# Optimization experiments

Measured on AMD Instinct MI355X. Metric: run time of the kernel, lower is better.

The kernel has to match this reference:

```python
"""Hybrid chunk-causal streaming-encoder layer (DEPTH layers, post-norm DeepNorm, adaLN conditioning).

Inputs:
  x (BATCH, SEQ, D_MODEL) float32 residual stream; c (BATCH, D_MODEL) float32 conditioning vector;
  per-layer parameters stacked on a leading DEPTH axis.
Output: (BATCH, SEQ, D_MODEL).

Per layer:
  token-mixing sub-layer: h = adaLN(LN(x), c); ONE combined input projection whose columns are partitioned into
    [diff-attn q | k | v | gMLP u | gMLP v]; head group B = differential attention (8 heads, NoPE, block-causal
    chunk mask, swept over 128-query blocks); head group A = chunked gMLP spatial gating (8 channel groups, 128x128
    position-mixing matrix per group, chunk-causal mask inside each 128 block); outputs concatenated -> ONE output
    projection; x <- LN(alpha*x + gate*mix).
  channel sub-layer: squared-ReLU MLP on adaLN(LN(x), c); x <- LN(alpha*x + gate*mlp).
"""
import math
import jax, jax.numpy as jnp
from jax import lax

D_MODEL = 2048
BATCH = 4
SEQ = 4096
DEPTH = 1

CHUNK = 64
MIX_WIDTH = D_MODEL
ATTN_WIDTH = MIX_WIDTH // 2
GMLP_WIDTH = MIX_WIDTH - ATTN_WIDTH
DIFF_HEAD_DIM = 64
DIFF_HEADS = ATTN_WIDTH // (2 * DIFF_HEAD_DIM)
Q_BLOCK = 128
GMLP_BLOCK = 128
GMLP_GROUPS = 8
GMLP_GROUP_DIM = GMLP_WIDTH // GMLP_GROUPS
IN_WIDTH = 3 * ATTN_WIDTH + 2 * GMLP_WIDTH
D_FF = 4 * D_MODEL
N_MOD = 6
DEEPNORM_ALPHA = (2.0 * DEPTH) ** 0.25
DEEPNORM_BETA = (8.0 * DEPTH) ** -0.25
LN_EPS = 1e-5


def _ln(x):
    """Parameter-free LayerNorm over the last axis, float32 statistics."""
    xf = x.astype(jnp.float32)
    mu = jnp.mean(xf, axis=-1, keepdims=True)
    var = jnp.mean(jnp.square(xf - mu), axis=-1, keepdims=True)
    return (xf - mu) * lax.rsqrt(var + LN_EPS)


def _rms(x):
    xf = x.astype(jnp.float32)
    return xf * lax.rsqrt(jnp.mean(jnp.square(xf), axis=-1, keepdims=True) + LN_EPS)


def diff_attention(q, k, v, lam, subln_g, lambda_init):
    """Differential attention, NoPE, block-causal chunk mask.
    q, k: (B, S, H, 2, Dh); v: (B, S, H, 2*Dh); lam: scalar. Returns (B, S, H*2*Dh)."""
    b, s, h, _, dh = q.shape
    nblk = s // Q_BLOCK
    scale = dh ** -0.5
    kf = k.astype(jnp.float32)
    vf = v.astype(jnp.float32)
    k_chunk = jnp.arange(s) // CHUNK
    qb = q.astype(jnp.float32).reshape(b, nblk, Q_BLOCK, h, 2, dh).transpose(1, 0, 2, 3, 4, 5)
    neg = jnp.finfo(jnp.float32).min

    def one_block(args):
        q_blk, i = args
        q_chunk = (i * Q_BLOCK + jnp.arange(Q_BLOCK)) // CHUNK
        mask = k_chunk[None, :] <= q_chunk[:, None]
        sc = jnp.einsum('bqhcd,bkhcd->bhcqk', q_blk, kf) * scale
        p = jax.nn.softmax(jnp.where(mask, sc, neg), axis=-1)
        w = p[:, :, 0] - lam * p[:, :, 1]
        return jnp.einsum('bhqk,bkhe->bqhe', w, vf)

    out = lax.map(one_block, (qb, jnp.arange(nblk)))
    out = out.transpose(1, 0, 2, 3, 4).reshape(b, s, h, 2 * dh)
    out = _rms(out) * subln_g * (1.0 - lambda_init)
    return out.reshape(b, s, h * 2 * dh)


def gmlp_spatial_gate(u, vg, ln_g, ln_b, ws, bs):
    """Chunked gMLP spatial gating: u * (W_s v + b) within 128-position blocks.
    u, vg: (B, S, G, dg); ln_g, ln_b: (G, dg); ws: (G, T, T); bs: (G, T). Returns (B, S, G*dg)."""
    b, s, g, dg = u.shape
    nb = s // GMLP_BLOCK
    vn = _ln(vg) * ln_g + ln_b
    vb = vn.reshape(b, nb, GMLP_BLOCK, g, dg)
    pos = jnp.arange(GMLP_BLOCK)
    mask = (pos[:, None] // CHUNK) >= (pos[None, :] // CHUNK)
    wm = jnp.where(mask[None], ws.astype(jnp.float32), 0.0)
    mixed = jnp.einsum('gts,bnsgd->bntgd', wm, vb) + bs.T.astype(jnp.float32)[None, None, :, :, None]
    return (u.astype(jnp.float32) * mixed.reshape(b, s, g, dg)).reshape(b, s, g * dg)


def setup_inputs(seed: int = 0) -> dict:
    key = jax.random.key(seed)
    ks = jax.random.split(key, 24)
    f32 = jnp.float32
    n = lambda k, shape, s: jax.random.normal(k, shape, f32) * s
    L = DEPTH
    return {
        "x": jax.random.normal(ks[0], (BATCH, SEQ, D_MODEL), f32),
        "c": jax.random.normal(ks[1], (BATCH, D_MODEL), f32),
        "w_ada": n(ks[2], (L, D_MODEL, N_MOD * D_MODEL), 0.1 * D_MODEL ** -0.5),
        "b_ada": n(ks[3], (L, N_MOD * D_MODEL), 0.01),
        "w_in": n(ks[4], (L, D_MODEL, IN_WIDTH), D_MODEL ** -0.5),
        "lambda_q1": n(ks[5], (L, DIFF_HEAD_DIM), 0.1),
        "lambda_k1": n(ks[6], (L, DIFF_HEAD_DIM), 0.1),
        "lambda_q2": n(ks[7], (L, DIFF_HEAD_DIM), 0.1),
        "lambda_k2": n(ks[8], (L, DIFF_HEAD_DIM), 0.1),
        "subln_g": 1.0 + n(ks[9], (L, 2 * DIFF_HEAD_DIM), 0.02),
        "gmlp_ln_g": 1.0 + n(ks[10], (L, GMLP_GROUPS, GMLP_GROUP_DIM), 0.02),
        "gmlp_ln_b": n(ks[11], (L, GMLP_GROUPS, GMLP_GROUP_DIM), 0.02),
        "gmlp_ws": n(ks[12], (L, GMLP_GROUPS, GMLP_BLOCK, GMLP_BLOCK), GMLP_BLOCK ** -0.5),
        "gmlp_bs": 1.0 + n(ks[13], (L, GMLP_GROUPS, GMLP_BLOCK), 0.02),
        "w_out": n(ks[14], (L, MIX_WIDTH, D_MODEL), DEEPNORM_BETA * MIX_WIDTH ** -0.5),
        "ln1_g": 1.0 + n(ks[15], (L, D_MODEL), 0.02),
        "ln1_b": n(ks[16], (L, D_MODEL), 0.02),
        "w_ff1": n(ks[17], (L, D_MODEL, D_FF), D_MODEL ** -0.5),
        "w_ff2": n(ks[18], (L, D_FF, D_MODEL), DEEPNORM_BETA * D_FF ** -0.5),
        "ln2_g": 1.0 + n(ks[19], (L, D_MODEL), 0.02),
        "ln2_b": n(ks[20], (L, D_MODEL), 0.02),
    }


def reference(x, c, w_ada, b_ada, w_in, lambda_q1, lambda_k1, lambda_q2, lambda_k2, subln_g,
              gmlp_ln_g, gmlp_ln_b, gmlp_ws, gmlp_bs, w_out, ln1_g, ln1_b, w_ff1, w_ff2, ln2_g, ln2_b):
    b, s, d = x.shape
    out_dtype = x.dtype
    h_stream = x.astype(jnp.float32)
    c_act = jax.nn.silu(c.astype(jnp.float32))
    for l in range(DEPTH):
        mod = (c_act @ w_ada[l] + b_ada[l]).reshape(b, N_MOD, d)
        sh1, sc1, g1, sh2, sc2, g2 = [mod[:, i][:, None, :] for i in range(N_MOD)]

        a_in = _ln(h_stream) * (1.0 + sc1) + sh1
        proj = a_in @ w_in[l]
        q, k, v, u, vg = jnp.split(proj, [ATTN_WIDTH, 2 * ATTN_WIDTH, 3 * ATTN_WIDTH,
                                          3 * ATTN_WIDTH + GMLP_WIDTH], axis=-1)
        q = q.reshape(b, s, DIFF_HEADS, 2, DIFF_HEAD_DIM)
        k = k.reshape(b, s, DIFF_HEADS, 2, DIFF_HEAD_DIM)
        v = v.reshape(b, s, DIFF_HEADS, 2 * DIFF_HEAD_DIM)
        lambda_init = 0.8 - 0.6 * math.exp(-0.3 * l)
        lam = (jnp.exp(jnp.sum(lambda_q1[l] * lambda_k1[l]))
               - jnp.exp(jnp.sum(lambda_q2[l] * lambda_k2[l])) + lambda_init)
        attn_out = diff_attention(q, k, v, lam, subln_g[l], lambda_init)

        u = jax.nn.gelu(u).reshape(b, s, GMLP_GROUPS, GMLP_GROUP_DIM)
        vg = jax.nn.gelu(vg).reshape(b, s, GMLP_GROUPS, GMLP_GROUP_DIM)
        gmlp_out = gmlp_spatial_gate(u, vg, gmlp_ln_g[l], gmlp_ln_b[l], gmlp_ws[l], gmlp_bs[l])

        mix = jnp.concatenate([attn_out, gmlp_out], axis=-1) @ w_out[l]
        h_stream = _ln(DEEPNORM_ALPHA * h_stream + (1.0 + g1) * mix) * ln1_g[l] + ln1_b[l]

        m_in = _ln(h_stream) * (1.0 + sc2) + sh2
        ff = jnp.square(jax.nn.relu(m_in @ w_ff1[l])) @ w_ff2[l]
        h_stream = _ln(DEEPNORM_ALPHA * h_stream + (1.0 + g2) * ff) * ln2_g[l] + ln2_b[l]
    return h_stream.astype(out_dtype)
```

## Files before the change

kernel.hip:

```cpp
#include <hip/hip_runtime.h>
#include <hip/hip_bf16.h>
#include <cstdio>
#include <cstdint>
#include <cmath>
__device__ __forceinline__ int fresh_tid() { int t = threadIdx.x; asm volatile("" : "+v"(t)); return t; }
namespace pg8 {
#define PG8_LAS __attribute__((address_space(3)))
typedef unsigned short bf16_t;
typedef short bf16x8 __attribute__((ext_vector_type(8)));
typedef float f32x4 __attribute__((ext_vector_type(4)));
typedef unsigned u32x4 __attribute__((ext_vector_type(4)));
constexpr int BM = 256, BK = 64, HALF = 128, HTB = HALF * BK * 2  , STAGE_BYTES = 8 * HTB, NXCD = 8, WGM = 8;

__host__ __device__ __forceinline__ int lds_byte(int r, int c) { const int st = (r >> 4) * 2 + (c >> 5), rr = r & 15, cc = c & 31, ob = rr * 64 + cc * 2; return st * 1024 + (ob ^ (((ob >> 9) & 1) << 5)); }
__host__ __device__ __forceinline__ void stage_rc(int b, int& R, int& C) { const int st = b / 1024, sb = b % 1024, swz = sb ^ (((sb >> 9) & 1) << 5); R = (st >> 1) * 16 + swz / 64; C = (st & 1) * 32 + (swz % 64) / 2; }
__host__ __device__ __forceinline__ int perm32(int rho) { const int n = rho >> 4, i = rho & 15; return 8 * (i >> 2) + 4 * n + (i & 3); }

struct Unit { int pm, pn; };
struct Gemm { const bf16_t* A; const bf16_t* Bt; int M, N, K; };

struct StaticOrder {
    int nM, nN, nwg, G, c;
    __host__ __device__ void init(int M, int N, int G_, int c_) { nM = M / BM; nN = N / BM; nwg = nM * nN; G = G_; c = c_; }
    __host__ __device__ bool next(int i, Unit& u) const {
// ... 175 lines not shown
            PG8_WAIT_V(8); PG8_WAIT_L(0); PG8_BAR; PG8_MMA(1, 0, At, B0); PG8_MMA(1, 1, At, B1); PG8_BAR; PG8_SCHED;
            PG8_LDB(B0, 1, 0); PG8_LDB(B1, 1, 1); PG8_SCHED; PG8_LDA(At, 1, 0); PG8_STAGE(PG8_SA(0, 1), a2 + hstep, voffA);
            PG8_WAIT_V(8); PG8_WAIT_L(0); PG8_BAR; PG8_MMA(0, 0, At, B0); PG8_MMA(0, 1, At, B1); PG8_BAR; PG8_SCHED;
            PG8_LDA(At, 1, 1); PG8_STAGE(PG8_SB(1, 0), b3, voffB); PG8_STAGE(PG8_SB(1, 1), b3 + hstep, voffB); PG8_STAGE(PG8_SA(1, 0), a3, voffA);
            PG8_WAIT_V(8); PG8_WAIT_L(0); PG8_BAR; PG8_MMA(1, 0, At, B0); PG8_MMA(1, 1, At, B1); PG8_BAR; PG8_SCHED;
            } else {
            PG8_LDB(B0, 0, 0); PG8_SCHED; PG8_LDA(At, 0, 0); PG8_STAGE(PG8_SA(1, 1), a1 + hstep, voffA);
            PG8_WAIT_L(8); PG8_BAR; PG8_WAIT_L(0); PG8_MMA(0, 0, At, B0); PG8_BAR; PG8_SCHED;
            PG8_LDB(B1, 0, 1); PG8_STAGE(PG8_SB(0, 0), b2, voffB);
            PG8_BAR; PG8_WAIT_L(0); PG8_MMA(0, 1, At, B1); PG8_BAR;
            PG8_LDA(At, 0, 1); PG8_STAGE(PG8_SA(0, 0), a2, voffA);
            PG8_BAR; PG8_WAIT_L(0); PG8_MMA(1, 0, At, B0); PG8_BAR; PG8_SCHED;
            PG8_STAGE(PG8_SB(0, 1), b2 + hstep, voffB);
            PG8_WAIT_V(6); PG8_BAR; PG8_MMA(1, 1, At, B1); PG8_BAR;
            PG8_LDB(B0, 1, 0); PG8_SCHED; PG8_LDA(At, 1, 0); PG8_STAGE(PG8_SA(0, 1), a2 + hstep, voffA);
            PG8_WAIT_L(8); PG8_BAR; PG8_WAIT_L(0); PG8_MMA(0, 0, At, B0); PG8_BAR; PG8_SCHED;
            PG8_LDB(B1, 1, 1); PG8_STAGE(PG8_SB(1, 0), b3, voffB);
            PG8_BAR; PG8_WAIT_L(0); PG8_MMA(0, 1, At, B1); PG8_BAR;
            PG8_LDA(At, 1, 1); PG8_STAGE(PG8_SA(1, 0), a3, voffA);
            PG8_BAR; PG8_WAIT_L(0); PG8_MMA(1, 0, At, B0); PG8_BAR; PG8_SCHED;
            PG8_STAGE(PG8_SB(1, 1), b3 + hstep, voffB);
            PG8_WAIT_V(6); PG8_BAR; PG8_MMA(1, 1, At, B1); PG8_BAR;
            }
        }
        if constexpr (ALIGN_EPI) { if (wr == 0) PG8_BAR; }
        if constexpr (!Epi::AFTER_DRAIN) { E(acc, cur, wr, wc, fr, fq); S.done(cur); }
        if (!has_next) break;
#pragma unroll
        for (int a = 0; a < 2; ++a)
#pragma unroll
            for (int b = 0; b < 2; ++b)
#pragma unroll
                for (int m = 0; m < 4; ++m)
#pragma unroll
                    for (int n = 0; n < 2; ++n) acc[a][b][m][n] = (f32x4){0.f, 0.f, 0.f, 0.f};
        cur = nxt; cA = nA; cB = nB; ++ui;
        if constexpr (ALIGN_EPI) { if (wr == 1) PG8_BAR; }
    }
    PG8_WAIT_V(0);
    if constexpr (!ALIGN_EPI) { if (wr == 0) PG8_BAR; }
    PG8_BAR;
    if constexpr (Epi::AFTER_DRAIN) { E.fused(acc, cur, wr, wc, fr, fq, lds, wid, lane); S.done(cur); }
#undef PG8_SA
#undef PG8_SB
#undef PG8_STAGE
#undef PG8_LDA
#undef PG8_LDB
#undef PG8_MMA
#undef PG8_WAIT_V
#undef PG8_WAIT_L
#undef PG8_BAR
#undef PG8_SCHED
}
}

#define LAS __attribute__((address_space(3)))
#define GAS __attribute__((address_space(1)))
namespace mix {
typedef unsigned short bf16;
typedef short bf16x8 __attribute__((ext_vector_type(8)));
typedef short s16x4 __attribute__((ext_vector_type(4)));
typedef short v4i16_t __attribute__((ext_vector_type(4)));
typedef float f32x16 __attribute__((ext_vector_type(16)));
typedef float f32x4 __attribute__((ext_vector_type(4)));
typedef unsigned u32x4 __attribute__((ext_vector_type(4)));
typedef LAS const char* lds_cptr;
constexpr int PITCH = 5120, SEQ = 4096, MIXP = 2048;
constexpr int COL_K = 1024, COL_V = 2048, COL_U = 3072, COL_G = 4096;
__device__ __forceinline__ int crow(int r, int hi) { return (r & 3) + 8 * (r >> 2) + 4 * hi; }
__device__ __forceinline__ unsigned cvtpk(float lo, float hi) { return pg8::cvt_pk_bf16(lo, hi); }
__device__ __forceinline__ float bf2f(unsigned short v) { return __uint_as_float((unsigned)v << 16); }
__device__ __forceinline__ void glds16(const void* gsrc, unsigned lds_dst) { unsigned keep;
    asm volatile("s_mov_b32 %0, m0\n\ts_mov_b32 m0, %2\n\ts_nop 0\n\tglobal_load_lds_dwordx4 %1, off\n\ts_mov_b32 m0, %0" : "=&s"(keep) : "v"(gsrc), "s"(lds_dst) : "memory"); }
__device__ __forceinline__ s16x4 vtr(lds_cptr p) { return __builtin_bit_cast(s16x4, __builtin_amdgcn_ds_read_tr16_b64_v4i16((LAS v4i16_t*)p)); }
#define MIX_MX3(a, b, c) __builtin_fmaxf(__builtin_fmaxf((a), (b)), (c))
__device__ __forceinline__ float rowmax(const f32x16& p0, const f32x16& p1) {
    float a = MIX_MX3(p0[0], p0[1], p1[0]), b = MIX_MX3(p0[2], p0[3], p1[1]); a = MIX_MX3(a, p1[2], p1[3]);
#pragma unroll
    for (int r = 4; r < 16; r += 4) { a = MIX_MX3(a, p0[r], p0[r + 1]); b = MIX_MX3(b, p0[r + 2], p0[r + 3]); a = MIX_MX3(a, p1[r], p1[r + 1]); b = MIX_MX3(b, p1[r + 2], p1[r + 3]); }
    float m = __builtin_fmaxf(a, b); auto rr = __builtin_amdgcn_permlane32_swap(__float_as_uint(m), __float_as_uint(m), false, false);
    return __builtin_fmaxf(__uint_as_float(rr[0]), __uint_as_float(rr[1])); }
#define MIX_MFMA(a, b, c) __builtin_amdgcn_mfma_f32_32x32x16_bf16(a, b, c, 0, 0, 0)

constexpr int SLOTB = 16384, A_LDS_K = 0, A_LDS_V = 2 * SLOTB;
__device__ __forceinline__ void attn_unit(int b, int h, int qb, const bf16* P, bf16* MIXO, LAS unsigned char* lds, LAS float* wsf_all, float lam, const float* subg) {
    const int tid = fresh_tid(), lane = tid & 63, r32 = lane & 31, hi = lane >> 5; const int wid = __builtin_amdgcn_readfirstlane(tid >> 6);
    const int c = wid >> 2, g = wid & 3;
    const long rowbase = (long)b * SEQ; const int q0 = qb * 128;
    const int NT = 2 * qb + 2, my_nt = 2 * qb + 1 + (g >> 1);
    const bf16* Qw = P + (rowbase + q0 + g * 32) * PITCH + h * 128 + c * 64;
    const bf16* Kh = P + rowbase * PITCH + COL_K + h * 128;
    const bf16* Vh = P + rowbase * PITCH + COL_V + h * 128;
    const unsigned lds0 = (unsigned)(uintptr_t)lds;
    LAS float* wsf = wsf_all + wid * 64;
    const bf16* ksrc = Kh + (long)lane * PITCH + wid * 8;
    const bf16* vsrc = Vh + (long)(16 * (wid & 3) + (lane >> 2)) * PITCH + (wid >> 2) * 32 + (lane & 3) * 8;
    const unsigned kdst = lds0 + A_LDS_K + wid * 1024, vdst = lds0 + A_LDS_V + wid * 1024;
#define DMA_T(t, slot) do { const bf16* ks_ = ksrc + (long)(t) * 64 * PITCH; const bf16* vs_ = vsrc + (long)(t) * 64 * PITCH; \
        glds16(ks_, (unsigned)__builtin_amdgcn_readfirstlane(kdst + (slot))); glds16(ks_ + 64, (unsigned)__builtin_amdgcn_readfirstlane(kdst + (slot) + 8192)); \
        glds16(vs_, (unsigned)__builtin_amdgcn_readfirstlane(vdst + (slot))); glds16(vs_ + 64, (unsigned)__builtin_amdgcn_readfirstlane(vdst + (slot) + 8192)); } while (0)
    DMA_T(0, 0);
    bf16x8 qr[4];
#pragma unroll
    for (int d0 = 0; d0 < 4; ++d0) qr[d0] = *reinterpret_cast<const bf16x8*>(Qw + (long)r32 * PITCH + d0 * 16 + hi * 8);
    float m_run = 0.f, l_run = 0.f;
    f32x16 o[4];
#pragma unroll
    for (int d0 = 0; d0 < 4; ++d0) o[d0] = f32x16{};
    const lds_cptr kp0 = (lds_cptr)lds + A_LDS_K + c * 8192 + hi * 1024 + r32 * 16;
    const lds_cptr vp0 = (lds_cptr)lds + A_LDS_V + ((lane >> 4) & 1) * 32 + (lane & 3) * 8 + (4 * hi + ((lane & 15) >> 2)) * 64;
    for (int t = 0; t < NT; ++t) {
        const int so = (t & 1) * SLOTB;
        if (t + 1 < NT) { DMA_T(t + 1, so ^ SLOTB); asm volatile("s_waitcnt vmcnt(4)" ::: "memory"); }
        else asm volatile("s_waitcnt vmcnt(0)" ::: "memory");
        asm volatile("s_barrier" ::: "memory");
        if (t < my_nt) {
            const lds_cptr kb = kp0 + so;
            f32x16 p0 = f32x16{}, p1 = f32x16{};
#pragma unroll
            for (int d0 = 0; d0 < 4; ++d0) {
                const bf16x8 b0 = *(const LAS bf16x8*)(kb + d0 * 2048), b1 = *(const LAS bf16x8*)(kb + d0 * 2048 + 512);
                p0 = MIX_MFMA(b0, qr[d0], p0); p1 = MIX_MFMA(b1, qr[d0], p1); }
            const float rm = rowmax(p0, p1);
            if (t == 0) m_run = rm;
            else if (__any(rm > m_run)) {
                const float mn = __builtin_fmaxf(m_run, rm), f = __builtin_amdgcn_exp2f(m_run - mn);
                l_run *= f; m_run = mn;
                if (hi == 0) wsf[r32] = f;
                asm volatile("s_waitcnt lgkmcnt(0)" ::: "memory");
#pragma unroll
                for (int r = 0; r < 16; ++r) { const float fr_ = wsf[crow(r, hi)];
#pragma unroll
                    for (int d0 = 0; d0 < 4; ++d0) o[d0][r] *= fr_; }
                asm volatile("s_waitcnt lgkmcnt(0)" ::: "memory");
            }
            float sacc = 0.f;
#pragma unroll
            for (int r = 0; r < 16; ++r) { p0[r] = __builtin_amdgcn_exp2f(p0[r] - m_run); p1[r] = __builtin_amdgcn_exp2f(p1[r] - m_run); sacc += p0[r] + p1[r]; }
            l_run += sacc;
            u32x4 pw[4];
            pw[0] = (u32x4){cvtpk(p0[0], p0[1]), cvtpk(p0[2], p0[3]), cvtpk(p0[4], p0[5]), cvtpk(p0[6], p0[7])};
            pw[1] = (u32x4){cvtpk(p0[8], p0[9]), cvtpk(p0[10], p0[11]), cvtpk(p0[12], p0[13]), cvtpk(p0[14], p0[15])};
            pw[2] = (u32x4){cvtpk(p1[0], p1[1]), cvtpk(p1[2], p1[3]), cvtpk(p1[4], p1[5]), cvtpk(p1[6], p1[7])};
            pw[3] = (u32x4){cvtpk(p1[8], p1[9]), cvtpk(p1[10], p1[11]), cvtpk(p1[12], p1[13]), cvtpk(p1[14], p1[15])};
            const lds_cptr vp = vp0 + so;
#pragma unroll
            for (int d0 = 0; d0 < 4; ++d0) {
#pragma unroll
                for (int ks = 0; ks < 4; ++ks) {
                    const s16x4 lo = vtr(vp + d0 * 4096 + ks * 1024), hh = vtr(vp + d0 * 4096 + ks * 1024 + 512);
                    const bf16x8 vf = (bf16x8){lo[0], lo[1], lo[2], lo[3], hh[0], hh[1], hh[2], hh[3]};
                    o[d0] = MIX_MFMA(__builtin_bit_cast(bf16x8, pw[ks]), vf, o[d0]); } }
        }
        asm volatile("s_waitcnt lgkmcnt(0)\n\ts_barrier" ::: "memory");
    }
#undef DMA_T
    { auto rr = __builtin_amdgcn_permlane32_swap(__float_as_uint(l_run), __float_as_uint(l_run), false, false); l_run = __uint_as_float(rr[0]) + __uint_as_float(rr[1]); }
    if (hi == 0) wsf[32 + r32] = l_run;
    asm volatile("s_waitcnt lgkmcnt(0)" ::: "memory");
    LAS float* stg = (LAS float*)lds;
#pragma unroll
    for (int r = 0; r < 16; ++r) { const int row = 32 * g + crow(r, hi); const float rl = __builtin_amdgcn_rcpf(wsf[32 + crow(r, hi)]);
#pragma unroll
        for (int d0 = 0; d0 < 4; ++d0) { const int e = 32 * d0 + r32; stg[((c * 128 + row) * 32 + ((e >> 2) ^ (row & 7))) * 4 + (e & 3)] = o[d0][r] * rl; } }
    asm volatile("s_waitcnt lgkmcnt(0)\n\ts_barrier" ::: "memory");
    {
        const int row = tid >> 2, qd = tid & 3;
        f32x4 a[8]; float ss = 0.f;
#pragma unroll
        for (int i = 0; i < 8; ++i) { const int ph = (row * 32 + ((8 * qd + i) ^ (row & 7))) * 4;
            const f32x4 v0 = *(const LAS f32x4*)(stg + ph), v1 = *(const LAS f32x4*)(stg + 128 * 128 + ph);
            a[i] = v0 - v1 * lam; ss += (a[i][0] * a[i][0] + a[i][1] * a[i][1]) + (a[i][2] * a[i][2] + a[i][3] * a[i][3]); }
        ss += __shfl_xor(ss, 1); ss += __shfl_xor(ss, 2);
        const float rs = 0.8f / sqrtf(ss * (1.0f / 128.0f) + 1e-5f);
        bf16* op = MIXO + (rowbase + q0 + row) * MIXP + h * 128 + 32 * qd;
        const float* gp = subg + 32 * qd;
#pragma unroll
        for (int i = 0; i < 8; i += 2) { const f32x4 g0 = *(const f32x4*)(gp + 4 * i), g1 = *(const f32x4*)(gp + 4 * i + 4);
            const f32x4 x0 = a[i] * g0 * rs, x1 = a[i + 1] * g1 * rs;
            u32x4 w; w.x = cvtpk(x0[0], x0[1]); w.y = cvtpk(x0[2], x0[3]); w.z = cvtpk(x1[0], x1[1]); w.w = cvtpk(x1[2], x1[3]);
            *(u32x4*)(op + 4 * i) = w; }
    }
    asm volatile("s_waitcnt lgkmcnt(0)\n\ts_barrier" ::: "memory");
}

constexpr int G_WM = 0, G_WMP = 136, G_VN = 36864;
__device__ __forceinline__ void gmlp_load_wm(const float* ws_g, LAS unsigned char* lds) {
    const int tid = fresh_tid(), t = tid >> 2, s0 = (tid & 3) * 32;
#pragma unroll
    for (int i = 0; i < 4; ++i) { const f32x4 a = *(const f32x4*)(ws_g + t * 128 + s0 + 8 * i), b = *(const f32x4*)(ws_g + t * 128 + s0 + 8 * i + 4);
        const bool keep = (t >> 6) >= ((s0 + 8 * i) >> 6);
        u32x4 w; w.x = cvtpk(a[0], a[1]); w.y = cvtpk(a[2], a[3]); w.z = cvtpk(b[0], b[1]); w.w = cvtpk(b[2], b[3]);
        if (!keep) w = (u32x4){0u, 0u, 0u, 0u};
        *(LAS u32x4*)(lds + G_WM + (t * G_WMP + s0 + 8 * i) * 2) = w; }
}
__device__ __forceinline__ void gmlp_item(int b, int nb, int g, const bf16* P, bf16* MIXO, LAS unsigned char* lds, const float* lng, const float* lnb, const float* bsg) {
    const int tid = fresh_tid(), lane = tid & 63, r32 = lane & 31, hi = lane >> 5; const int wid = __builtin_amdgcn_readfirstlane(tid >> 6);
    const long rowbase = (long)b * SEQ + nb * 128;
    {
        const int s = tid >> 2, qd = tid & 3;
        const bf16* vp = P + (rowbase + s) * PITCH + COL_G + g * 128 + qd * 32;
        float v[32]; float sum = 0.f;
#pragma unroll
        for (int i = 0; i < 4; ++i) { const u32x4 w = *(const u32x4*)(vp + 8 * i);
#pragma unroll
            for (int j = 0; j < 4; ++j) { v[8 * i + 2 * j] = __uint_as_float(w[j] << 16); v[8 * i + 2 * j + 1] = __uint_as_float(w[j] & 0xffff0000u); } }
#pragma unroll
        for (int i = 0; i < 32; ++i) sum += v[i];
        sum += __shfl_xor(sum, 1); sum += __shfl_xor(sum, 2);
        const float mean = sum * (1.0f / 128.0f); float sq = 0.f;
#pragma unroll
        for (int i = 0; i < 32; ++i) { v[i] -= mean; sq += v[i] * v[i]; }
        sq += __shfl_xor(sq, 1); sq += __shfl_xor(sq, 2);
        const float rstd = 1.0f / sqrtf(sq * (1.0f / 128.0f) + 1e-5f);
        const float* gg = lng + g * 128 + qd * 32; const float* gb = lnb + g * 128 + qd * 32;
        LAS unsigned char* dst = lds + G_VN + ((qd * 8 + (s >> 4)) * 16 + (s & 15)) * 64;
#pragma unroll
        for (int i = 0; i < 4; ++i) { float y[8];
#pragma unroll
            for (int j = 0; j < 8; ++j) y[j] = v[8 * i + j] * rstd * gg[8 * i + j] + gb[8 * i + j];
            u32x4 w; w.x = cvtpk(y[0], y[1]); w.y = cvtpk(y[2], y[3]); w.z = cvtpk(y[4], y[5]); w.w = cvtpk(y[6], y[7]);
            *(LAS u32x4*)(dst + 16 * i) = w; }
    }
    asm volatile("s_waitcnt lgkmcnt(0)" ::: "memory"); __builtin_amdgcn_s_barrier(); asm volatile("" ::: "memory");
    const int tm = wid >> 1;
    const lds_cptr ap = (lds_cptr)lds + G_WM + ((32 * tm + r32) * G_WMP + 8 * hi) * 2;
    const lds_cptr vb = (lds_cptr)lds + G_VN + (8 * hi + ((lane & 15) >> 2)) * 64 + ((lane >> 4) & 1) * 32 + (lane & 3) * 8;
#pragma unroll
    for (int dd = 0; dd < 2; ++dd) { const int dn = (wid & 1) * 2 + dd;
        f32x16 acc = f32x16{};
#pragma unroll
        for (int ks = 0; ks < 8; ++ks) {
            const bf16x8 af = *(const LAS bf16x8*)(ap + ks * 32);
            const s16x4 lo = vtr(vb + (dn * 8 + ks) * 1024), hh = vtr(vb + (dn * 8 + ks) * 1024 + 256);
            const bf16x8 vf = (bf16x8){lo[0], lo[1], lo[2], lo[3], hh[0], hh[1], hh[2], hh[3]};
            acc = MIX_MFMA(af, vf, acc); }
        const int d = 32 * dn + r32;
#pragma unroll
        for (int r = 0; r < 16; ++r) { const int t = 32 * tm + crow(r, hi);
            const float uu = bf2f(P[(rowbase + t) * PITCH + COL_U + g * 128 + d]);
            const float val = uu * (acc[r] + bsg[g * 128 + t]);
// ... 348 lines not shown
```

Before: 1.929 ms.

## Triple-buffer attention K/V tiles and prefetch K fragments into registers

The attention inner loop moves from double to triple buffering of K/V tiles in LDS, issuing the DMA two tiles ahead. This leaves one barrier per iteration instead of two. K fragments for the next tile are loaded into registers during the current PV MFMAs, and K gets an XOR-swizzled LDS layout to cut bank conflicts. V reads are split into two halves interleaved with the MFMAs under sched_barrier fences. This raises LDS footprint and register pressure, which could lower occupancy. Disabled duplicate-work probe macros are also added.

```diff
diff --git a/kernel.hip b/kernel.hip
--- a/kernel.hip
+++ b/kernel.hip
@@ -281,7 +281,12 @@
     return __builtin_fmaxf(__uint_as_float(rr[0]), __uint_as_float(rr[1])); }
 #define MIX_MFMA(a, b, c) __builtin_amdgcn_mfma_f32_32x32x16_bf16(a, b, c, 0, 0, 0)
 
-constexpr int SLOTB = 16384, A_LDS_K = 0, A_LDS_V = 2 * SLOTB;
+constexpr int SLOTB = 16384, A_NSLOT = 3, A_LDS_K = 0, A_LDS_V = A_NSLOT * SLOTB;
+#define MIX_SBAR() __builtin_amdgcn_sched_barrier(0)
+#define ATT_DUP_DMA 0
+#define ATT_DUP_VREAD 0
+#define ATT_DUP_QK 0
+#define ATT_DUP_EXP 0
 __device__ __forceinline__ void attn_unit(int b, int h, int qb, const bf16* P, bf16* MIXO, LAS unsigned char* lds, LAS float* wsf_all, float lam, const float* subg) {
     const int tid = fresh_tid(), lane = tid & 63, r32 = lane & 31, hi = lane >> 5; const int wid = __builtin_amdgcn_readfirstlane(tid >> 6);
     const int c = wid >> 2, g = wid & 3;
@@ -292,13 +297,13 @@
     const bf16* Vh = P + rowbase * PITCH + COL_V + h * 128;
     const unsigned lds0 = (unsigned)(uintptr_t)lds;
     LAS float* wsf = wsf_all + wid * 64;
-    const bf16* ksrc = Kh + (long)lane * PITCH + wid * 8;
+    const bf16* ksrc = Kh + (long)(8 * wid + (lane >> 3)) * PITCH + (((lane & 7) ^ ((4 * (wid & 1) + (lane >> 4)) & 7)) * 8);
     const bf16* vsrc = Vh + (long)(16 * (wid & 3) + (lane >> 2)) * PITCH + (wid >> 2) * 32 + (lane & 3) * 8;
     const unsigned kdst = lds0 + A_LDS_K + wid * 1024, vdst = lds0 + A_LDS_V + wid * 1024;
 #define DMA_T(t, slot) do { const bf16* ks_ = ksrc + (long)(t) * 64 * PITCH; const bf16* vs_ = vsrc + (long)(t) * 64 * PITCH; \
         glds16(ks_, (unsigned)__builtin_amdgcn_readfirstlane(kdst + (slot))); glds16(ks_ + 64, (unsigned)__builtin_amdgcn_readfirstlane(kdst + (slot) + 8192)); \
         glds16(vs_, (unsigned)__builtin_amdgcn_readfirstlane(vdst + (slot))); glds16(vs_ + 64, (unsigned)__builtin_amdgcn_readfirstlane(vdst + (slot) + 8192)); } while (0)
-    DMA_T(0, 0);
+    DMA_T(0, 0); DMA_T(1, SLOTB);
     bf16x8 qr[4];
 #pragma unroll
     for (int d0 = 0; d0 < 4; ++d0) qr[d0] = *reinterpret_cast<const bf16x8*>(Qw + (long)r32 * PITCH + d0 * 16 + hi * 8);
@@ -306,20 +311,40 @@
     f32x16 o[4];
 #pragma unroll
     for (int d0 = 0; d0 < 4; ++d0) o[d0] = f32x16{};
-    const lds_cptr kp0 = (lds_cptr)lds + A_LDS_K + c * 8192 + hi * 1024 + r32 * 16;
+    const lds_cptr kpr = (lds_cptr)lds + A_LDS_K + c * 8192 + r32 * 128;
+    const int ksw = (r32 >> 1) & 7;
+    const int kq0 = ((0 + hi) ^ ksw) * 16, kq1 = ((2 + hi) ^ ksw) * 16, kq2 = ((4 + hi) ^ ksw) * 16, kq3 = ((6 + hi) ^ ksw) * 16;
     const lds_cptr vp0 = (lds_cptr)lds + A_LDS_V + ((lane >> 4) & 1) * 32 + (lane & 3) * 8 + (4 * hi + ((lane & 15) >> 2)) * 64;
+    bf16x8 kf[8];
+#define KLOAD1(so_, d0_, kq_) do { kf[2 * (d0_)] = *(const LAS bf16x8*)(kpr + (so_) + (kq_)); kf[2 * (d0_) + 1] = *(const LAS bf16x8*)(kpr + (so_) + (kq_) + 4096); } while (0)
+#define KLOAD(so_) do { KLOAD1(so_, 0, kq0); KLOAD1(so_, 1, kq1); KLOAD1(so_, 2, kq2); KLOAD1(so_, 3, kq3); } while (0)
+#define VFRAG(dst, vp_, d0_, ks_) do { const s16x4 lo_ = vtr((vp_) + (d0_) * 4096 + (ks_) * 1024), hh_ = vtr((vp_) + (d0_) * 4096 + (ks_) * 1024 + 512); \
+        dst = (bf16x8){lo_[0], lo_[1], lo_[2], lo_[3], hh_[0], hh_[1], hh_[2], hh_[3]}; } while (0)
+    int so = 0, so1 = SLOTB, so2 = 2 * SLOTB;
     for (int t = 0; t < NT; ++t) {
-        const int so = (t & 1) * SLOTB;
-        if (t + 1 < NT) { DMA_T(t + 1, so ^ SLOTB); asm volatile("s_waitcnt vmcnt(4)" ::: "memory"); }
-        else asm volatile("s_waitcnt vmcnt(0)" ::: "memory");
-        asm volatile("s_barrier" ::: "memory");
+        asm volatile("s_waitcnt vmcnt(0) lgkmcnt(0)\n\ts_barrier" ::: "memory");
+        if (t + 2 < NT) { DMA_T(t + 2, so2); if (ATT_DUP_DMA) DMA_T(t + 2, so2); }
+        if (t == 0) KLOAD(0);
         if (t < my_nt) {
-            const lds_cptr kb = kp0 + so;
             f32x16 p0 = f32x16{}, p1 = f32x16{};
-#pragma unroll
-            for (int d0 = 0; d0 < 4; ++d0) {
-                const bf16x8 b0 = *(const LAS bf16x8*)(kb + d0 * 2048), b1 = *(const LAS bf16x8*)(kb + d0 * 2048 + 512);
-                p0 = MIX_MFMA(b0, qr[d0], p0); p1 = MIX_MFMA(b1, qr[d0], p1); }
+            MIX_SBAR();
+#pragma unroll
+            for (int d0 = 0; d0 < 4; ++d0) { p0 = MIX_MFMA(kf[2 * d0], qr[d0], p0); p1 = MIX_MFMA(kf[2 * d0 + 1], qr[d0], p1); }
+            if (ATT_DUP_QK) { f32x16 q0 = f32x16{}, q1 = f32x16{};
+#pragma unroll
+                for (int d0 = 0; d0 < 4; ++d0) { q0 = MIX_MFMA(kf[2 * d0], qr[d0], q0); q1 = MIX_MFMA(kf[2 * d0 + 1], qr[d0], q1); }
+                asm volatile("" :: "v"(q0), "v"(q1)); }
+            MIX_SBAR();
+            const lds_cptr vp = vp0 + so;
+            bf16x8 va[8], vb[8];
+#pragma unroll
+            for (int i = 0; i < 8; ++i) VFRAG(va[i], vp, i >> 2, i & 3);
+            if (ATT_DUP_VREAD) { bf16x8 vd[8];
+#pragma unroll
+                for (int i = 0; i < 8; ++i) { VFRAG(vd[i], vp, 2 + (i >> 2), i & 3); asm volatile("" :: "v"(vd[i])); }
+#pragma unroll
+                for (int i = 0; i < 8; ++i) { VFRAG(vd[i], vp, i >> 2, i & 3); asm volatile("" :: "v"(vd[i])); } }
+            MIX_SBAR();
             const float rm = rowmax(p0, p1);
             if (t == 0) m_run = rm;
             else if (__any(rm > m_run)) {
@@ -335,25 +360,33 @@
             }
             float sacc = 0.f;
 #pragma unroll
-            for (int r = 0; r < 16; ++r) { p0[r] = __builtin_amdgcn_exp2f(p0[r] - m_run); p1[r] = __builtin_amdgcn_exp2f(p1[r] - m_run); sacc += p0[r] + p1[r]; }
+            for (int r = 0; r < 16; ++r) { if (ATT_DUP_EXP) { float e0 = __builtin_amdgcn_exp2f(p0[r] - m_run - 1.0f), e1 = __builtin_amdgcn_exp2f(p1[r] - m_run - 1.0f); asm volatile("" :: "v"(e0), "v"(e1)); }
+                p0[r] = __builtin_amdgcn_exp2f(p0[r] - m_run); p1[r] = __builtin_amdgcn_exp2f(p1[r] - m_run); sacc += p0[r] + p1[r]; }
             l_run += sacc;
             u32x4 pw[4];
             pw[0] = (u32x4){cvtpk(p0[0], p0[1]), cvtpk(p0[2], p0[3]), cvtpk(p0[4], p0[5]), cvtpk(p0[6], p0[7])};
             pw[1] = (u32x4){cvtpk(p0[8], p0[9]), cvtpk(p0[10], p0[11]), cvtpk(p0[12], p0[13]), cvtpk(p0[14], p0[15])};
             pw[2] = (u32x4){cvtpk(p1[0], p1[1]), cvtpk(p1[2], p1[3]), cvtpk(p1[4], p1[5]), cvtpk(p1[6], p1[7])};
             pw[3] = (u32x4){cvtpk(p1[8], p1[9]), cvtpk(p1[10], p1[11]), cvtpk(p1[12], p1[13]), cvtpk(p1[14], p1[15])};
-            const lds_cptr vp = vp0 + so;
-#pragma unroll
-            for (int d0 = 0; d0 < 4; ++d0) {
-#pragma unroll
-                for (int ks = 0; ks < 4; ++ks) {
-                    const s16x4 lo = vtr(vp + d0 * 4096 + ks * 1024), hh = vtr(vp + d0 * 4096 + ks * 1024 + 512);
-                    const bf16x8 vf = (bf16x8){lo[0], lo[1], lo[2], lo[3], hh[0], hh[1], hh[2], hh[3]};
-                    o[d0] = MIX_MFMA(__builtin_bit_cast(bf16x8, pw[ks]), vf, o[d0]); } }
+            MIX_SBAR();
+#pragma unroll
+            for (int i = 0; i < 8; ++i) VFRAG(vb[i], vp, 2 + (i >> 2), i & 3);
+            MIX_SBAR();
+#pragma unroll
+            for (int i = 0; i < 8; ++i) o[i >> 2] = MIX_MFMA(__builtin_bit_cast(bf16x8, pw[i & 3]), va[i], o[i >> 2]);
+            MIX_SBAR();
+            if (t + 1 < NT) KLOAD(so1);
+            MIX_SBAR();
+#pragma unroll
+            for (int i = 0; i < 8; ++i) o[2 + (i >> 2)] = MIX_MFMA(__builtin_bit_cast(bf16x8, pw[i & 3]), vb[i], o[2 + (i >> 2)]);
+            MIX_SBAR();
         }
-        asm volatile("s_waitcnt lgkmcnt(0)\n\ts_barrier" ::: "memory");
+        { const int s_ = so; so = so1; so1 = so2; so2 = s_; }
     }
 #undef DMA_T
+#undef KLOAD
+#undef VFRAG
+    asm volatile("s_waitcnt vmcnt(0) lgkmcnt(0)\n\ts_barrier" ::: "memory");
     { auto rr = __builtin_amdgcn_permlane32_swap(__float_as_uint(l_run), __float_as_uint(l_run), false, false); l_run = __uint_as_float(rr[0]) + __uint_as_float(rr[1]); }
     if (hi == 0) wsf[32 + r32] = l_run;
     asm volatile("s_waitcnt lgkmcnt(0)" ::: "memory");
```

Result: faster. 1.876 ms (-2.7%).

## Software-pipeline diff-attention loop with triple-buffered K/V and lazy softmax rescale

Applied to the files above, without the earlier changes.

Restructures the attention inner loop so QK^T MFMAs for tile t+1 interleave with the exp, bf16 packing and PV MFMAs of tile t, using explicit scheduling barriers. K is triple-buffered in LDS with a new swizzled layout, and V loads are split from K loads. The running max is updated only when it rises past a threshold (lazy rescaling), and the final causal tile is masked to -inf instead of skipped per wave. The aim is to hide LDS and exp latency behind matrix work and avoid frequent rescales, at the cost of more LDS, more registers and much more complex code.

```diff
diff --git a/kernel.hip b/kernel.hip
--- a/kernel.hip
+++ b/kernel.hip
@@ -281,81 +281,144 @@
     return __builtin_fmaxf(__uint_as_float(rr[0]), __uint_as_float(rr[1])); }
 #define MIX_MFMA(a, b, c) __builtin_amdgcn_mfma_f32_32x32x16_bf16(a, b, c, 0, 0, 0)
 
-constexpr int SLOTB = 16384, A_LDS_K = 0, A_LDS_V = 2 * SLOTB;
+constexpr int SLOTB = 16384, A_NSLOT = 3, A_LDS_K = 0, A_LDS_V = A_NSLOT * SLOTB;
+#define MIX_SBAR() __builtin_amdgcn_sched_barrier(0)
+#define MIX_PIN(x) asm volatile("" : "+v"(x))
+#define ATT_THRL 2.0f
 __device__ __forceinline__ void attn_unit(int b, int h, int qb, const bf16* P, bf16* MIXO, LAS unsigned char* lds, LAS float* wsf_all, float lam, const float* subg) {
     const int tid = fresh_tid(), lane = tid & 63, r32 = lane & 31, hi = lane >> 5; const int wid = __builtin_amdgcn_readfirstlane(tid >> 6);
     const int c = wid >> 2, g = wid & 3;
     const long rowbase = (long)b * SEQ; const int q0 = qb * 128;
-    const int NT = 2 * qb + 2, my_nt = 2 * qb + 1 + (g >> 1);
+    const int NT = 2 * qb + 2;
     const bf16* Qw = P + (rowbase + q0 + g * 32) * PITCH + h * 128 + c * 64;
     const bf16* Kh = P + rowbase * PITCH + COL_K + h * 128;
     const bf16* Vh = P + rowbase * PITCH + COL_V + h * 128;
     const unsigned lds0 = (unsigned)(uintptr_t)lds;
     LAS float* wsf = wsf_all + wid * 64;
-    const bf16* ksrc = Kh + (long)lane * PITCH + wid * 8;
+    const bf16* ksrc = Kh + (long)(8 * wid + (lane >> 3)) * PITCH + (((lane & 7) ^ ((4 * (wid & 1) + (lane >> 4)) & 7)) * 8);
     const bf16* vsrc = Vh + (long)(16 * (wid & 3) + (lane >> 2)) * PITCH + (wid >> 2) * 32 + (lane & 3) * 8;
     const unsigned kdst = lds0 + A_LDS_K + wid * 1024, vdst = lds0 + A_LDS_V + wid * 1024;
-#define DMA_T(t, slot) do { const bf16* ks_ = ksrc + (long)(t) * 64 * PITCH; const bf16* vs_ = vsrc + (long)(t) * 64 * PITCH; \
-        glds16(ks_, (unsigned)__builtin_amdgcn_readfirstlane(kdst + (slot))); glds16(ks_ + 64, (unsigned)__builtin_amdgcn_readfirstlane(kdst + (slot) + 8192)); \
+#define DMA_K(t, slot) do { const bf16* ks_ = ksrc + (long)(t) * 64 * PITCH; \
+        glds16(ks_, (unsigned)__builtin_amdgcn_readfirstlane(kdst + (slot))); glds16(ks_ + 64, (unsigned)__builtin_amdgcn_readfirstlane(kdst + (slot) + 8192)); } while (0)
+#define DMA_V(t, slot) do { const bf16* vs_ = vsrc + (long)(t) * 64 * PITCH; \
         glds16(vs_, (unsigned)__builtin_amdgcn_readfirstlane(vdst + (slot))); glds16(vs_ + 64, (unsigned)__builtin_amdgcn_readfirstlane(vdst + (slot) + 8192)); } while (0)
-    DMA_T(0, 0);
+    const lds_cptr kpr = (lds_cptr)lds + A_LDS_K + c * 8192 + r32 * 128;
+    const int ksw = (r32 >> 1) & 7;
+    const int kq0 = ((0 + hi) ^ ksw) * 16, kq1 = ((2 + hi) ^ ksw) * 16, kq2 = ((4 + hi) ^ ksw) * 16, kq3 = ((6 + hi) ^ ksw) * 16;
+    const lds_cptr vp0 = (lds_cptr)lds + A_LDS_V + ((lane >> 4) & 1) * 32 + (lane & 3) * 8 + (4 * hi + ((lane & 15) >> 2)) * 64;
+    DMA_K(0, 0); DMA_V(0, 0); DMA_K(1, SLOTB);
     bf16x8 qr[4];
 #pragma unroll
     for (int d0 = 0; d0 < 4; ++d0) qr[d0] = *reinterpret_cast<const bf16x8*>(Qw + (long)r32 * PITCH + d0 * 16 + hi * 8);
-    float m_run = 0.f, l_run = 0.f;
+    float mhat = 0.f, l_reg = 0.f;
     f32x16 o[4];
 #pragma unroll
     for (int d0 = 0; d0 < 4; ++d0) o[d0] = f32x16{};
-    const lds_cptr kp0 = (lds_cptr)lds + A_LDS_K + c * 8192 + hi * 1024 + r32 * 16;
-    const lds_cptr vp0 = (lds_cptr)lds + A_LDS_V + ((lane >> 4) & 1) * 32 + (lane & 3) * 8 + (4 * hi + ((lane & 15) >> 2)) * 64;
-    for (int t = 0; t < NT; ++t) {
-        const int so = (t & 1) * SLOTB;
-        if (t + 1 < NT) { DMA_T(t + 1, so ^ SLOTB); asm volatile("s_waitcnt vmcnt(4)" ::: "memory"); }
-        else asm volatile("s_waitcnt vmcnt(0)" ::: "memory");
-        asm volatile("s_barrier" ::: "memory");
-        if (t < my_nt) {
-            const lds_cptr kb = kp0 + so;
-            f32x16 p0 = f32x16{}, p1 = f32x16{};
-#pragma unroll
-            for (int d0 = 0; d0 < 4; ++d0) {
-                const bf16x8 b0 = *(const LAS bf16x8*)(kb + d0 * 2048), b1 = *(const LAS bf16x8*)(kb + d0 * 2048 + 512);
-                p0 = MIX_MFMA(b0, qr[d0], p0); p1 = MIX_MFMA(b1, qr[d0], p1); }
-            const float rm = rowmax(p0, p1);
-            if (t == 0) m_run = rm;
-            else if (__any(rm > m_run)) {
-                const float mn = __builtin_fmaxf(m_run, rm), f = __builtin_amdgcn_exp2f(m_run - mn);
-                l_run *= f; m_run = mn;
-                if (hi == 0) wsf[r32] = f;
-                asm volatile("s_waitcnt lgkmcnt(0)" ::: "memory");
-#pragma unroll
-                for (int r = 0; r < 16; ++r) { const float fr_ = wsf[crow(r, hi)];
-#pragma unroll
-                    for (int d0 = 0; d0 < 4; ++d0) o[d0][r] *= fr_; }
-                asm volatile("s_waitcnt lgkmcnt(0)" ::: "memory");
-            }
-            float sacc = 0.f;
-#pragma unroll
-            for (int r = 0; r < 16; ++r) { p0[r] = __builtin_amdgcn_exp2f(p0[r] - m_run); p1[r] = __builtin_amdgcn_exp2f(p1[r] - m_run); sacc += p0[r] + p1[r]; }
-            l_run += sacc;
-            u32x4 pw[4];
-            pw[0] = (u32x4){cvtpk(p0[0], p0[1]), cvtpk(p0[2], p0[3]), cvtpk(p0[4], p0[5]), cvtpk(p0[6], p0[7])};
-            pw[1] = (u32x4){cvtpk(p0[8], p0[9]), cvtpk(p0[10], p0[11]), cvtpk(p0[12], p0[13]), cvtpk(p0[14], p0[15])};
-            pw[2] = (u32x4){cvtpk(p1[0], p1[1]), cvtpk(p1[2], p1[3]), cvtpk(p1[4], p1[5]), cvtpk(p1[6], p1[7])};
-            pw[3] = (u32x4){cvtpk(p1[8], p1[9]), cvtpk(p1[10], p1[11]), cvtpk(p1[12], p1[13]), cvtpk(p1[14], p1[15])};
-            const lds_cptr vp = vp0 + so;
-#pragma unroll
-            for (int d0 = 0; d0 < 4; ++d0) {
-#pragma unroll
-                for (int ks = 0; ks < 4; ++ks) {
-                    const s16x4 lo = vtr(vp + d0 * 4096 + ks * 1024), hh = vtr(vp + d0 * 4096 + ks * 1024 + 512);
-                    const bf16x8 vf = (bf16x8){lo[0], lo[1], lo[2], lo[3], hh[0], hh[1], hh[2], hh[3]};
-                    o[d0] = MIX_MFMA(__builtin_bit_cast(bf16x8, pw[ks]), vf, o[d0]); } }
-        }
-        asm volatile("s_waitcnt lgkmcnt(0)\n\ts_barrier" ::: "memory");
-    }
-#undef DMA_T
-    { auto rr = __builtin_amdgcn_permlane32_swap(__float_as_uint(l_run), __float_as_uint(l_run), false, false); l_run = __uint_as_float(rr[0]) + __uint_as_float(rr[1]); }
-    if (hi == 0) wsf[32 + r32] = l_run;
+    const f32x16 zero16 = f32x16{};
+    bool resc = false;
+    f32x16 pA0, pA1, pB0, pB1; bf16x8 kf[8]; s16x4 vlo[4], vhi[4]; u32x4 pw0, pw1, pw2, pw3;
+    int sl_prev = 0, sl_cur = 0, sl_next = SLOTB;
+#define ROT() do { sl_prev = sl_cur; sl_cur = sl_next; sl_next = (sl_next == (A_NSLOT - 1) * SLOTB) ? 0 : sl_next + SLOTB; } while (0)
+#define WAIT_BAR(N) asm volatile("s_waitcnt vmcnt(" #N ") lgkmcnt(0)\n\ts_barrier" ::: "memory")
+#define KRD1(so_, d0_, kq_) do { kf[2 * (d0_)] = *(const LAS bf16x8*)(kpr + (so_) + (kq_)); kf[2 * (d0_) + 1] = *(const LAS bf16x8*)(kpr + (so_) + (kq_) + 4096); } while (0)
+#define RESC() do { if (resc) { asm volatile("s_waitcnt lgkmcnt(0)" ::: "memory"); \
+        _Pragma("unroll") for (int r = 0; r < 16; ++r) { const float f_ = wsf[crow(r, hi)]; _Pragma("unroll") for (int d_ = 0; d_ < 4; ++d_) o[d_][r] *= f_; } } } while (0)
+    DMA_K(2, 2 * SLOTB);
+    WAIT_BAR(6);
+    KRD1(0, 0, kq0); KRD1(0, 1, kq1); KRD1(0, 2, kq2); KRD1(0, 3, kq3);
+    pA0 = MIX_MFMA(kf[0], qr[0], zero16); pA1 = MIX_MFMA(kf[1], qr[0], zero16);
+#pragma unroll
+    for (int d0 = 1; d0 < 4; ++d0) { pA0 = MIX_MFMA(kf[2 * d0], qr[d0], pA0); pA1 = MIX_MFMA(kf[2 * d0 + 1], qr[d0], pA1); }
+    { const float rm = rowmax(pA0, pA1); mhat = rm;
+#pragma unroll
+      for (int r = 0; r < 16; ++r) { pA0[r] = __builtin_amdgcn_exp2f(pA0[r] - rm); pA1[r] = __builtin_amdgcn_exp2f(pA1[r] - rm); } }
+    WAIT_BAR(0);
+    DMA_K(3, 0); DMA_V(1, SLOTB); ROT();
+    KRD1(sl_cur, 0, kq0); KRD1(sl_cur, 1, kq1); KRD1(sl_cur, 2, kq2); KRD1(sl_cur, 3, kq3);
+    if (NT > 2) { WAIT_BAR(4); } else { WAIT_BAR(0); }
+#define PKW(Pp, B) cvtpk(Pp[B], Pp[B + 1])
+#define PAF(k) __builtin_bit_cast(bf16x8, pw##k)
+#define VFR(i) (bf16x8){vlo[i][0], vlo[i][1], vlo[i][2], vlo[i][3], vhi[i][0], vhi[i][1], vhi[i][2], vhi[i][3]}
+#define VRD(i, f) do { vlo[i] = vtr(vp_ + (((f) >> 2) * 4096 + ((f) & 3) * 1024)); vhi[i] = vtr(vp_ + (((f) >> 2) * 4096 + ((f) & 3) * 1024 + 512)); } while (0)
+#define GAPA(MF, A0, A1, A2, A3, W0, W1, PW) do { MF; sacc += A0; sacc += A1; sacc += A2; sacc += A3; MIX_PIN(sacc); W0; W1; MIX_PIN(PW); MIX_SBAR(); } while (0)
+#define EX(v) __builtin_amdgcn_exp2f((v) - mhat)
+#define GAPB(MF, X, B) do { MF; X[B] = EX(X[B]); X[B + 1] = EX(X[B + 1]); MIX_PIN(X); MIX_SBAR(); } while (0)
+#define STEP(C0, C1, P0, P1, t, GK, GV, GL, LAST) do { MIX_SBAR(); \
+    const lds_cptr vp_ = vp0 + sl_prev; \
+    float sacc = (P0[0] + P0[1]); \
+    GAPA(C0 = MIX_MFMA(kf[0], qr[0], zero16), P0[2], P0[3], P0[4], P0[5],     pw0[0] = PKW(P0, 0),  pw0[1] = PKW(P0, 2),  pw0); \
+    GAPA(C1 = MIX_MFMA(kf[1], qr[0], zero16), P0[6], P0[7], P0[8], P0[9],     pw0[2] = PKW(P0, 4),  pw0[3] = PKW(P0, 6),  pw0); \
+    GAPA(C0 = MIX_MFMA(kf[2], qr[1], C0),   P0[10], P0[11], P0[12], P0[13], pw1[0] = PKW(P0, 8),  pw1[1] = PKW(P0, 10), pw1); \
+    GAPA(C1 = MIX_MFMA(kf[3], qr[1], C1),   P0[14], P0[15], P1[0], P1[1],   pw1[2] = PKW(P0, 12), pw1[3] = PKW(P0, 14), pw1); \
+    VRD(0, 0); MIX_SBAR(); GAPA(C0 = MIX_MFMA(kf[4], qr[2], C0),   P1[2], P1[3], P1[4], P1[5],     pw2[0] = PKW(P1, 0),  pw2[1] = PKW(P1, 2),  pw2); \
+    VRD(1, 1); MIX_SBAR(); GAPA(C1 = MIX_MFMA(kf[5], qr[2], C1),   P1[6], P1[7], P1[8], P1[9],     pw2[2] = PKW(P1, 4),  pw2[3] = PKW(P1, 6),  pw2); \
+    VRD(2, 2); MIX_SBAR(); GAPA(C0 = MIX_MFMA(kf[6], qr[3], C0),   P1[10], P1[11], P1[12], P1[13], pw3[0] = PKW(P1, 8),  pw3[1] = PKW(P1, 10), pw3); \
+    VRD(3, 3); MIX_SBAR(); GAPA(C1 = MIX_MFMA(kf[7], qr[3], C1),   P1[14], P1[15], 0.f, 0.f,       pw3[2] = PKW(P1, 12), pw3[3] = PKW(P1, 14), pw3); \
+    l_reg += sacc; \
+    if (GK) { DMA_K((t) + 3, sl_cur); } if (GV) { DMA_V((t) + 1, sl_next); } \
+    if (LAST) { if (g < 2) { _Pragma("unroll") for (int r = 0; r < 16; ++r) { C0[r] = -INFINITY; C1[r] = -INFINITY; } } } \
+    { const float rm = rowmax(C0, C1) - mhat; \
+      resc = false; \
+      if (__builtin_expect(__any(rm > ATT_THRL), 0)) { const float dl = __builtin_fmaxf(rm, 0.f); mhat += dl; \
+        const float f = __builtin_amdgcn_exp2f(-dl); l_reg *= f; if (hi == 0) wsf[r32] = f; resc = true; } } \
+    MIX_SBAR(); \
+    GAPB(o[0] = MIX_MFMA(PAF(0), VFR(0), o[0]), C0, 0);  VRD(0, 4);  MIX_SBAR(); \
+    GAPB(o[0] = MIX_MFMA(PAF(1), VFR(1), o[0]), C0, 2);  VRD(1, 5);  MIX_SBAR(); \
+    GAPB(o[0] = MIX_MFMA(PAF(2), VFR(2), o[0]), C0, 4);  VRD(2, 6);  MIX_SBAR(); \
+    GAPB(o[0] = MIX_MFMA(PAF(3), VFR(3), o[0]), C0, 6);  VRD(3, 7);  MIX_SBAR(); \
+    GAPB(o[1] = MIX_MFMA(PAF(0), VFR(0), o[1]), C0, 8);  VRD(0, 8);  MIX_SBAR(); \
+    GAPB(o[1] = MIX_MFMA(PAF(1), VFR(1), o[1]), C0, 10); VRD(1, 9);  MIX_SBAR(); \
+    GAPB(o[1] = MIX_MFMA(PAF(2), VFR(2), o[1]), C0, 12); VRD(2, 10); MIX_SBAR(); \
+    GAPB(o[1] = MIX_MFMA(PAF(3), VFR(3), o[1]), C0, 14); VRD(3, 11); MIX_SBAR(); \
+    GAPB(o[2] = MIX_MFMA(PAF(0), VFR(0), o[2]), C1, 0);  VRD(0, 12); MIX_SBAR(); \
+    GAPB(o[2] = MIX_MFMA(PAF(1), VFR(1), o[2]), C1, 2);  VRD(1, 13); MIX_SBAR(); \
+    GAPB(o[2] = MIX_MFMA(PAF(2), VFR(2), o[2]), C1, 4);  VRD(2, 14); MIX_SBAR(); \
+    GAPB(o[2] = MIX_MFMA(PAF(3), VFR(3), o[2]), C1, 6);  VRD(3, 15); MIX_SBAR(); \
+    GAPB(o[3] = MIX_MFMA(PAF(0), VFR(0), o[3]), C1, 8);  if (GL) { KRD1(sl_next, 0, kq0); } MIX_SBAR(); \
+    GAPB(o[3] = MIX_MFMA(PAF(1), VFR(1), o[3]), C1, 10); if (GL) { KRD1(sl_next, 1, kq1); } MIX_SBAR(); \
+    GAPB(o[3] = MIX_MFMA(PAF(2), VFR(2), o[3]), C1, 12); if (GL) { KRD1(sl_next, 2, kq2); } MIX_SBAR(); \
+    GAPB(o[3] = MIX_MFMA(PAF(3), VFR(3), o[3]), C1, 14); if (GL) { KRD1(sl_next, 3, kq3); } MIX_SBAR(); \
+    } while (0)
+#define ENDW(tt) do { if ((tt) + 3 < NT) { WAIT_BAR(4); } else if ((tt) + 2 < NT) { WAIT_BAR(2); } else { WAIT_BAR(0); } } while (0)
+    int t = 1;
+    for (; t + 5 < NT; t += 2) {
+        STEP(pB0, pB1, pA0, pA1, t, true, true, true, false);     WAIT_BAR(4); RESC(); ROT();
+        STEP(pA0, pA1, pB0, pB1, t + 1, true, true, true, false); WAIT_BAR(4); RESC(); ROT();
+    }
+    for (; t + 1 < NT; t += 2) {
+        STEP(pB0, pB1, pA0, pA1, t, (t + 3 < NT), (t + 1 < NT), (t + 1 < NT), false);       ENDW(t);     RESC(); ROT();
+        STEP(pA0, pA1, pB0, pB1, t + 1, (t + 4 < NT), (t + 2 < NT), (t + 2 < NT), false);   ENDW(t + 1); RESC(); ROT();
+    }
+    STEP(pB0, pB1, pA0, pA1, NT - 1, false, false, false, true); RESC();
+    { float sacc = 0.f;
+#pragma unroll
+      for (int r = 0; r < 16; ++r) sacc += pB0[r] + pB1[r];
+      l_reg += sacc;
+      pw0 = (u32x4){PKW(pB0, 0), PKW(pB0, 2), PKW(pB0, 4), PKW(pB0, 6)}; pw1 = (u32x4){PKW(pB0, 8), PKW(pB0, 10), PKW(pB0, 12), PKW(pB0, 14)};
+      pw2 = (u32x4){PKW(pB1, 0), PKW(pB1, 2), PKW(pB1, 4), PKW(pB1, 6)}; pw3 = (u32x4){PKW(pB1, 8), PKW(pB1, 10), PKW(pB1, 12), PKW(pB1, 14)};
+      const lds_cptr vp_ = vp0 + sl_cur;
+#pragma unroll
+      for (int d0 = 0; d0 < 4; ++d0) {
+          VRD(0, 4 * d0); VRD(1, 4 * d0 + 1); VRD(2, 4 * d0 + 2); VRD(3, 4 * d0 + 3);
+          o[d0] = MIX_MFMA(PAF(0), VFR(0), o[d0]); o[d0] = MIX_MFMA(PAF(1), VFR(1), o[d0]); o[d0] = MIX_MFMA(PAF(2), VFR(2), o[d0]); o[d0] = MIX_MFMA(PAF(3), VFR(3), o[d0]); } }
+#undef DMA_K
+#undef DMA_V
+#undef ROT
+#undef WAIT_BAR
+#undef KRD1
+#undef RESC
+#undef PKW
+#undef PAF
+#undef VFR
+#undef VRD
+#undef GAPA
+#undef GAPB
+#undef EX
+#undef STEP
+#undef ENDW
+    asm volatile("s_waitcnt vmcnt(0) lgkmcnt(0)\n\ts_barrier" ::: "memory");
+    { auto rr = __builtin_amdgcn_permlane32_swap(__float_as_uint(l_reg), __float_as_uint(l_reg), false, false); l_reg = __uint_as_float(rr[0]) + __uint_as_float(rr[1]); }
+    if (hi == 0) wsf[32 + r32] = l_reg;
     asm volatile("s_waitcnt lgkmcnt(0)" ::: "memory");
     LAS float* stg = (LAS float*)lds;
 #pragma unroll
```

New measurement: 1.837 ms. 1.05x faster.
